# Kernel optimization log

Measured on AMD Instinct MI355X. Metric: run time of the kernel, lower is better.

The kernel has to match this reference:

```python
"""One inference step of a hybrid diffusion / flow-matching backbone (DEPTH layers, shared weights).

Every layer: adaLN-modulated sandwich-normed parallel-head-group token mixer
(MLA attention | chunked spatial-gating MLP | short gated conv, one combined input
projection, one output projection) followed by an adaLN-modulated sandwich-normed
squared-ReLU MLP.

Inputs:
  x_prompt    (BATCH, SEQ, D_MODEL)                  context tokens of new requests
  x_sample    (DEC_BATCH, DEC_SEQ, D_MODEL)          noisy latent tokens (grid, GRID_W columns)
  cache_ckv   (DEC_BATCH, DEPTH, PAST_LEN, KV_LORA)  cached normalised MLA latent of context
  cache_krope (DEC_BATCH, DEPTH, PAST_LEN, QK_ROPE)  cached (unrotated) decoupled rope key of context
  c           (DEC_BATCH, D_MODEL)                   conditioning vector of latent requests
  c_ctx       (D_MODEL,)                             learned constant conditioning of context tokens
  + per-layer weights stacked along a leading DEPTH axis.
Output tuple:
  (y_prompt  (BATCH, SEQ, D_MODEL),
   y_sample  (DEC_BATCH, DEC_SEQ, D_MODEL),
   new_ckv   (BATCH, DEPTH, SEQ, KV_LORA),
   new_krope (BATCH, DEPTH, SEQ, QK_ROPE))
"""
import math
import jax, jax.numpy as jnp
from jax import lax

D_MODEL = 1024
BATCH = 32
SEQ = 256
DEPTH = 4
DEC_BATCH = 4
DEC_SEQ = 1024
PAST_LEN = 512

GRID_W = 64
N_HEADS_A = 4
QK_NOPE = 128
QK_ROPE = 64
V_HEAD = 128
Q_LORA = 384
KV_LORA = 256
WIDTH_A = N_HEADS_A * V_HEAD
ROPE_THETA = 10000.0
WIDTH_B = 256
N_HEADS_B = 4
HEAD_B = WIDTH_B // N_HEADS_B
CHUNK = 128
WIDTH_C = 256
CONV_W = 3
D_FF = 4 * D_MODEL
MIX_WIDTH = WIDTH_A + WIDTH_B + WIDTH_C
IN_SPLITS = (Q_LORA, KV_LORA, QK_ROPE, WIDTH_B, WIDTH_B, WIDTH_C, WIDTH_C, WIDTH_C)
IN_COLS = Q_LORA + KV_LORA + QK_ROPE + 2 * WIDTH_B + 3 * WIDTH_C
N_MOD = 6
EPS = 1e-6


def rmsnorm(x, g):
    xf = x.astype(jnp.float32)
    y = xf * lax.rsqrt(jnp.mean(xf * xf, axis=-1, keepdims=True) + EPS)
    return (y * g.astype(jnp.float32)).astype(x.dtype)


def axial_rope_tables(n_tokens):
    """cos/sin of shape (N, 2, QK_ROPE//4): axis 0 = grid row, axis 1 = grid column."""
    rows = n_tokens // GRID_W
    row = jnp.repeat(jnp.arange(rows, dtype=jnp.float32), GRID_W)
    col = jnp.tile(jnp.arange(GRID_W, dtype=jnp.float32), rows)
    nf = QK_ROPE // 4
    inv = ROPE_THETA ** (-jnp.arange(nf, dtype=jnp.float32) / nf)
    ang = jnp.stack([row[:, None] * inv, col[:, None] * inv], axis=1)
    return jnp.cos(ang), jnp.sin(ang)


def apply_axial_rope(x, cos, sin):
    """x (..., N, QK_ROPE); first half of dims rotated by row, second half by column."""
    xs = x.astype(jnp.float32).reshape(x.shape[:-1] + (2, 2, QK_ROPE // 4))
    x1, x2 = xs[..., 0, :], xs[..., 1, :]
    out = jnp.stack([x1 * cos - x2 * sin, x1 * sin + x2 * cos], axis=-2)
    return out.reshape(x.shape).astype(x.dtype)


def split_projection(z):
    idx, acc = [], 0
    for s in IN_SPLITS[:-1]:
        acc += s
        idx.append(acc)
    return jnp.split(z, idx, axis=-1)


def modulation(cond, w_ada, b_ada):
    """cond (B, D) -> six (B, 1, D) tensors: shift/scale/gate for mixer and for MLP."""
    m = jax.nn.silu(cond) @ w_ada + b_ada
    return jnp.split(m[:, None, :], N_MOD, axis=-1)


def mla_queries(q_c, g_q, w_uq):
    q = jnp.einsum('bnr,rhd->bhnd', rmsnorm(q_c, g_q), w_uq)
    return q[..., :QK_NOPE], q[..., QK_NOPE:]


def mla_keys_values(ckv, w_ukv):
    kv = jnp.einsum('blr,rhd->bhld', ckv, w_ukv)
    return kv[..., :QK_NOPE], kv[..., QK_NOPE:]


def mla_attend(q_nope, q_rope, k_nope, k_rope, v):
    b, _, n, _ = q_nope.shape
    scale = 1.0 / math.sqrt(QK_NOPE + QK_ROPE)
    s = (jnp.einsum('bhnd,bhld->bhnl', q_nope, k_nope)
         + jnp.einsum('bhnd,bld->bhnl', q_rope, k_rope)) * scale
    p = jax.nn.softmax(s.astype(jnp.float32), axis=-1).astype(v.dtype)
    o = jnp.einsum('bhnl,bhld->bnhd', p, v)
    return o.reshape(b, n, WIDTH_A)


def chunk_gmlp(u, v, g_v, w_s, b_s):
    """u * (W_s v + b) with W_s (N_HEADS_B, CHUNK, CHUNK) mixing positions inside each 128-chunk."""
    b, n, _ = v.shape
    vn = rmsnorm(v, g_v).reshape(b, n // CHUNK, CHUNK, N_HEADS_B, HEAD_B)
    mixed = jnp.einsum('hpq,bcqhd->bcphd', w_s, vn) + b_s.T[None, None, :, :, None]
    return u * mixed.reshape(b, n, WIDTH_B)


def short_conv(bg, cg, hh, w_conv):
    """B * centred depthwise width-3 conv(C * h)."""
    n = hh.shape[1]
    z = cg * hh
    pad = CONV_W // 2
    zp = jnp.pad(z, ((0, 0), (pad, pad), (0, 0)))
    y = zp[:, 0:n] * w_conv[0]
    for k in range(1, CONV_W):
        y = y + zp[:, k:k + n] * w_conv[k]
    return bg * y


def trunk_layer(x, cond, ctx_ckv, ctx_krope, rope,
                w_ada, b_ada, g_pre_mix, w_in, g_q, w_uq, g_kv, w_ukv,
                g_v, w_s, b_s, w_conv, w_out, g_post_mix,
                g_pre_ffn, w_ff1, w_ff2, g_post_ffn):
    """Context mode when ctx_ckv is None (no position, attend to self only);
    latent mode otherwise (axial rope, one softmax over cached context keys + latent keys)."""
    sh1, sc1, ga1, sh2, sc2, ga2 = modulation(cond, w_ada, b_ada)
    h = rmsnorm(x, g_pre_mix) * (1.0 + sc1) + sh1
    q_c, ckv_raw, kr, u, v, bg, cg, hh = split_projection(h @ w_in)
    u = jax.nn.gelu(u)
    v = jax.nn.gelu(v)
    ckv = rmsnorm(ckv_raw, g_kv)
    q_nope, q_rope = mla_queries(q_c, g_q, w_uq)
    k_nope, v_a = mla_keys_values(ckv, w_ukv)
    if ctx_ckv is None:
        o_a = mla_attend(q_nope, q_rope, k_nope, kr, v_a)
    else:
        cos, sin = rope
        q_rope = apply_axial_rope(q_rope, cos, sin)
        kr_lat = apply_axial_rope(kr, cos, sin)
        kc_nope, vc = mla_keys_values(ctx_ckv, w_ukv)
        o_a = mla_attend(q_nope, q_rope,
                         jnp.concatenate([kc_nope, k_nope], axis=2),
                         jnp.concatenate([ctx_krope, kr_lat], axis=1),
                         jnp.concatenate([vc, v_a], axis=2))
    o_b = chunk_gmlp(u, v, g_v, w_s, b_s)
    o_c = short_conv(bg, cg, hh, w_conv)
    mix = jnp.concatenate([o_a, o_b, o_c], axis=-1) @ w_out
    x = x + ga1 * rmsnorm(mix, g_post_mix)
    h2 = rmsnorm(x, g_pre_ffn) * (1.0 + sc2) + sh2
    f = jnp.square(jax.nn.relu(h2 @ w_ff1)) @ w_ff2
    x = x + ga2 * rmsnorm(f, g_post_ffn)
    return x, ckv, kr


def setup_inputs(seed: int = 0) -> dict:
    key = jax.random.key(seed)
    ks = jax.random.split(key, 24)
    f32 = jnp.float32

    def nrm(k, shape, scale):
        return jax.random.normal(k, shape, f32) * scale

    def gain(k, shape):
        return 1.0 + 0.02 * jax.random.normal(k, shape, f32)

    return {
        "x_prompt": nrm(ks[0], (BATCH, SEQ, D_MODEL), 1.0),
        "x_sample": nrm(ks[1], (DEC_BATCH, DEC_SEQ, D_MODEL), 1.0),
        "cache_ckv": nrm(ks[2], (DEC_BATCH, DEPTH, PAST_LEN, KV_LORA), 1.0),
        "cache_krope": nrm(ks[3], (DEC_BATCH, DEPTH, PAST_LEN, QK_ROPE), 1.0),
        "c": nrm(ks[4], (DEC_BATCH, D_MODEL), 1.0),
        "c_ctx": nrm(ks[5], (D_MODEL,), 1.0),
        "w_ada": nrm(ks[6], (DEPTH, D_MODEL, N_MOD * D_MODEL), 0.5 * D_MODEL ** -0.5),
        "b_ada": nrm(ks[7], (DEPTH, N_MOD * D_MODEL), 0.02),
        "g_pre_mix": gain(ks[8], (DEPTH, D_MODEL)),
        "w_in": nrm(ks[9], (DEPTH, D_MODEL, IN_COLS), D_MODEL ** -0.5),
        "g_q": gain(ks[10], (DEPTH, Q_LORA)),
        "w_uq": nrm(ks[11], (DEPTH, Q_LORA, N_HEADS_A, QK_NOPE + QK_ROPE), Q_LORA ** -0.5),
        "g_kv": gain(ks[12], (DEPTH, KV_LORA)),
        "w_ukv": nrm(ks[13], (DEPTH, KV_LORA, N_HEADS_A, QK_NOPE + V_HEAD), KV_LORA ** -0.5),
        "g_v": gain(ks[14], (DEPTH, WIDTH_B)),
        "w_s": nrm(ks[15], (DEPTH, N_HEADS_B, CHUNK, CHUNK), CHUNK ** -0.5),
        "b_s": 1.0 + nrm(ks[16], (DEPTH, N_HEADS_B, CHUNK), 0.02),
        "w_conv": nrm(ks[17], (DEPTH, CONV_W, WIDTH_C), CONV_W ** -0.5),
        "w_out": nrm(ks[18], (DEPTH, MIX_WIDTH, D_MODEL), MIX_WIDTH ** -0.5),
        "g_post_mix": gain(ks[19], (DEPTH, D_MODEL)),
        "g_pre_ffn": gain(ks[20], (DEPTH, D_MODEL)),
        "w_ff1": nrm(ks[21], (DEPTH, D_MODEL, D_FF), D_MODEL ** -0.5),
        "w_ff2": nrm(ks[22], (DEPTH, D_FF, D_MODEL), D_FF ** -0.5),
        "g_post_ffn": gain(ks[23], (DEPTH, D_MODEL)),
    }


def reference(x_prompt, x_sample, cache_ckv, cache_krope, c, c_ctx,
              w_ada, b_ada, g_pre_mix, w_in, g_q, w_uq, g_kv, w_ukv,
              g_v, w_s, b_s, w_conv, w_out, g_post_mix,
              g_pre_ffn, w_ff1, w_ff2, g_post_ffn):
    rope = axial_rope_tables(x_sample.shape[1])
    cond_ctx = c_ctx[None, :]
    xp, xs = x_prompt, x_sample
    ckv_list, kr_list = [], []
    for l in range(DEPTH):
        layer_w = (w_ada[l], b_ada[l], g_pre_mix[l], w_in[l], g_q[l], w_uq[l], g_kv[l], w_ukv[l],
                   g_v[l], w_s[l], b_s[l], w_conv[l], w_out[l], g_post_mix[l],
                   g_pre_ffn[l], w_ff1[l], w_ff2[l], g_post_ffn[l])
        xp, ckv_l, kr_l = trunk_layer(xp, cond_ctx, None, None, None, *layer_w)
        ckv_list.append(ckv_l)
        kr_list.append(kr_l)
        xs, _, _ = trunk_layer(xs, c, cache_ckv[:, l], cache_krope[:, l], rope, *layer_w)
    new_ckv = jnp.stack(ckv_list, axis=1)
    new_krope = jnp.stack(kr_list, axis=1)
    return (xp, xs, new_ckv, new_krope)
```

## Files before the change

kernel.hip:

```cpp
#include <hip/hip_runtime.h>
#include <hip/hip_cooperative_groups.h>
#include <cstdio>
namespace cg = cooperative_groups;

#ifndef MK_PER_PHASE
#define MK_PER_PHASE 0
#endif

#ifndef PROBE_DUP
#define PROBE_DUP -1
#endif
#define LAS __attribute__((address_space(3)))
typedef unsigned short bf16;
typedef short bf16x8 __attribute__((ext_vector_type(8)));
typedef float f32x2 __attribute__((ext_vector_type(2)));
typedef float f32x4 __attribute__((ext_vector_type(4)));
typedef float f32x16 __attribute__((ext_vector_type(16)));
typedef unsigned u32x2 __attribute__((ext_vector_type(2)));
typedef unsigned u32x4 __attribute__((ext_vector_type(4)));

constexpr int DM = 1024, NTOK_P = 8192, NTOK_S = 4096, NTOK = 12288, NROWKV = 14336;
constexpr int DEPTH = 4, INC = 1984, DFF = 4096;
constexpr int ZQ = 0, ZCKV = 384, ZKR = 640, ZU = 704, ZV = 960, ZBG = 1216, ZCG = 1472, ZHH = 1728;
constexpr float EPS = 1e-6f;
// ... 270 lines not shown
        for (int bj = 0; bj < 2; ++bj) {
            const int g0 = u.pn * 256 + bj * 128 + wc * 32, within0 = g0 % 192; const bool isrope = within0 >= 128; const int a = (within0 - 128) >> 5;
#pragma unroll
            for (int ai = 0; ai < 2; ++ai)
#pragma unroll
                for (int m = 0; m < 4; ++m) { const int row = row0 + ai * 128 + m * 16;
                    f32x4 x1 = acc[ai][bj][m][0], x2 = acc[ai][bj][m][1];
                    if (sample && isrope) { const int ntok = (row - NTOK_P) & 1023;
                        const f32x4 cs = *(const f32x4*)(ropec + ntok * 32 + a * 16 + 4 * fq), sn = *(const f32x4*)(ropes + ntok * 32 + a * 16 + 4 * fq);
                        const f32x4 o1 = x1 * cs - x2 * sn, o2 = x1 * sn + x2 * cs; x1 = o1; x2 = o2; }
                    x1 = x1 * QSCALE; x2 = x2 * QSCALE;
                    bf16* p = Q + (size_t)row * 768 + g0 + 4 * fq;
                    *(u32x2*)p = pk4(x1); *(u32x2*)(p + 16) = pk4(x2); asm volatile("" ::: "memory"); }
        }
    }
};
struct EpiKV {
    static constexpr bool PERM = false;
    bf16* KN; bf16* VTP; bf16* VTS;
    __device__ __forceinline__ void operator()(const f32x4 (&acc)[2][2][4][2], const pg8::Unit& u, int wr, int wc, int, int) const {
        const int ln = fresh_lane(), fr = ln & 15, fq = ln >> 4;
        const int h = u.pn, pm = u.pm;
        bf16* vt; int keys, keybase;
        if (pm < 32) { vt = VTP + (size_t)((pm * 4 + h) * 128) * 256; keys = 256; keybase = 0; }
        else if (pm < 48) { const int b = (pm - 32) >> 2; vt = VTS + (size_t)((b * 4 + h) * 128) * 1536; keys = 1536; keybase = 512 + ((pm - 32) & 3) * 256; }
        else { const int b = (pm - 48) >> 1; vt = VTS + (size_t)((b * 4 + h) * 128) * 1536; keys = 1536; keybase = ((pm - 48) & 1) * 256; }
#pragma unroll
        for (int ai = 0; ai < 2; ++ai)
#pragma unroll
            for (int m = 0; m < 4; ++m) { const int rloc = wr * 64 + fr + ai * 128 + m * 16;
                bf16* kp = KN + (size_t)(pm * 256 + rloc) * 512 + h * 128 + wc * 32 + 4 * fq;
#pragma unroll
                for (int n = 0; n < 2; ++n) *(u32x2*)(kp + 16 * n) = pk4(acc[ai][0][m][n]);
#pragma unroll
                for (int n = 0; n < 2; ++n) { const f32x4 v = acc[ai][1][m][n]; const u32x2 w = pk4(v);
                    bf16* vp = vt + (size_t)(wc * 32 + 16 * n + 4 * fq) * keys + keybase + rloc;
                    vp[0] = (bf16)(w.x & 0xffffu); vp[keys] = (bf16)(w.x >> 16); vp[2 * keys] = (bf16)(w.y & 0xffffu); vp[3 * keys] = (bf16)(w.y >> 16); }
                asm volatile("" ::: "memory");
            }
    }
};

struct Args {
    const float *x_prompt, *x_sample, *cache_ckv, *cache_krope, *c, *c_ctx, *w_ada, *b_ada, *g_pre_mix, *w_in, *g_q, *w_uq, *g_kv, *w_ukv,
                *g_v, *w_s, *b_s, *w_conv, *w_out, *g_post_mix, *g_pre_ffn, *w_ff1, *w_ff2, *g_post_ffn;
    float* out; unsigned char* ws; int ph_lo, ph_hi;
};

__device__ __forceinline__ void p0_transpose_item(const float* W, int K, int N, bf16* WT, LAS float* scr, int item, int lane, float scale = 1.0f) {
    const int nblk = N / 32, kb = item / nblk, nb = item % nblk, k0 = 64 * kb, n0 = 32 * nb;
#pragma unroll 8
    for (int i = 0; i < 32; ++i) { const int kk = 2 * i + (lane >> 5); scr[kk * 33 + (lane & 31)] = W[(size_t)(k0 + kk) * N + n0 + (lane & 31)]; }
    asm volatile("s_waitcnt lgkmcnt(0)" ::: "memory");
    const int c = lane & 7;
#pragma unroll
    for (int j = 0; j < 4; ++j) { const int n = (lane >> 3) + 8 * j; const LAS float* s = scr + (8 * c) * 33 + n;
        u32x4 o; o.x = cvt_pk_bf16(s[0 * 33] * scale, s[1 * 33] * scale); o.y = cvt_pk_bf16(s[2 * 33] * scale, s[3 * 33] * scale); o.z = cvt_pk_bf16(s[4 * 33] * scale, s[5 * 33] * scale); o.w = cvt_pk_bf16(s[6 * 33] * scale, s[7 * 33] * scale);
        *(u32x4*)(WT + (size_t)(n0 + n) * K + k0 + 8 * c) = o; }
    asm volatile("s_waitcnt lgkmcnt(0)" ::: "memory");
}

__device__ __forceinline__ void convert_layer(const Args& A, LAS unsigned char* lds, int l, int gwi, int nw, int wave, int lane) {
    unsigned char* ws = A.ws;
    LAS float* scr = (LAS float*)(lds + wave * 16384);
    constexpr int I_IN = 16 * 62, I_UQ = 6 * 24, I_UKV = 4 * 32, I_OUT = 16 * 32, I_F1 = 16 * 128, I_F2 = 64 * 32, I_L = I_IN + I_UQ + I_UKV + I_OUT + I_F1 + I_F2;
    for (int it = gwi; it < I_L; it += nw) {
        int r = it;
        if (r < I_IN) { p0_transpose_item(A.w_in + (size_t)l * 1024 * INC, 1024, INC, (bf16*)(ws + WS_WIN) + (size_t)l * 2048 * 1024, scr, r, lane); continue; } r -= I_IN;
        if (r < I_UQ) { p0_transpose_item(A.w_uq + (size_t)l * 384 * 768, 384, 768, (bf16*)(ws + WS_WUQ) + (size_t)l * 768 * 384, scr, r, lane, QSCALE); continue; } r -= I_UQ;
        if (r < I_UKV) { p0_transpose_item(A.w_ukv + (size_t)l * 256 * 1024, 256, 1024, (bf16*)(ws + WS_WUKV) + (size_t)l * 1024 * 256, scr, r, lane); continue; } r -= I_UKV;
        if (r < I_OUT) { p0_transpose_item(A.w_out + (size_t)l * 1024 * 1024, 1024, 1024, (bf16*)(ws + WS_WOUT) + (size_t)l * 1024 * 1024, scr, r, lane); continue; } r -= I_OUT;
        if (r < I_F1) { p0_transpose_item(A.w_ff1 + (size_t)l * 1024 * 4096, 1024, 4096, (bf16*)(ws + WS_WFF1) + (size_t)l * 4096 * 1024, scr, r, lane); continue; } r -= I_F1;
        p0_transpose_item(A.w_ff2 + (size_t)l * 4096 * 1024, 4096, 1024, (bf16*)(ws + WS_WFF2) + (size_t)l * 1024 * 4096, scr, r, lane);
    }
}

__device__ __forceinline__ void phase_prologue(const Args& A, LAS unsigned char* lds, int wave) {
    const int lane = fresh_lane(), tid = wave * 64 + lane;
    unsigned char* ws = A.ws;
    const int bid = blockIdx.x, G = gridDim.x;
    { const int gt = bid * 512 + tid;
      if (gt < 32768) { const int n = gt >> 5, a = (gt >> 4) & 1, f = gt & 15; const int pos = a == 0 ? (n >> 6) : (n & 63);
          double inv = 1.0; for (int i = 0; i < f; ++i) inv *= 0.5623413251903491;
          double rev = (double)pos * inv * 0.15915494309189535; rev -= floor(rev);
          const float rf = (float)rev;
          ((float*)(ws + WS_ROPE))[gt] = __builtin_amdgcn_cosf(rf); ((float*)(ws + WS_ROPE))[32768 + gt] = __builtin_amdgcn_sinf(rf); } }
    for (int it = bid; it < 192; it += G) {
        const int l = it / 48, cgp = it % 48;
        LAS float* sl = (LAS float*)lds;
        for (int i = tid; i < 5120; i += 512) { const int ci = i >> 10, k = i & 1023; const float v = ci == 0 ? A.c_ctx[k] : A.c[(ci - 1) * 1024 + k]; sl[i] = v / (1.0f + __expf(-v)); }
        __syncthreads();
        float a0[5], a1[5];
#pragma unroll
        for (int ci = 0; ci < 5; ++ci) { a0[ci] = 0.f; a1[ci] = 0.f; }
        const float* wp = A.w_ada + ((size_t)l * 1024 + wave * 128) * 6144 + cgp * 128 + 2 * lane;
#pragma unroll 8
        for (int kk = 0; kk < 128; ++kk) { const f32x2 wv = *(const f32x2*)(wp + (size_t)kk * 6144); const int k = wave * 128 + kk;
#pragma unroll
            for (int ci = 0; ci < 5; ++ci) { const float s = sl[ci * 1024 + k]; a0[ci] += s * wv.x; a1[ci] += s * wv.y; } }
        LAS float* part = (LAS float*)(lds + 32768);
#pragma unroll
        for (int ci = 0; ci < 5; ++ci) { part[(wave * 5 + ci) * 128 + 2 * lane] = a0[ci]; part[(wave * 5 + ci) * 128 + 2 * lane + 1] = a1[ci]; }
        __syncthreads();
        for (int i = tid; i < 640; i += 512) { const int ci = i >> 7, col = i & 127; float s = 0.f;
#pragma unroll
            for (int w = 0; w < 8; ++w) s += part[(w * 5 + ci) * 128 + col];
            const int gcol = cgp * 128 + col; ((float*)(ws + WS_MOD))[(l * 5 + ci) * 6144 + gcol] = s + A.b_ada[l * 6144 + gcol]; }
        __syncthreads();
    }
    convert_layer(A, lds, 0, bid * 8 + wave, G * 8, wave, lane);
}

__device__ __forceinline__ int cond_of_row(int r) { return r < NTOK_P ? 0 : 1 + ((r - NTOK_P) >> 10); }

__device__ __forceinline__ void norm_mod_store(const f32x4 (&v)[4], const LAS float* g, const LAS float* sc, const LAS float* sh, bf16* hrow, int lane) {
    float ss = 0.f;
#pragma unroll
    for (int j = 0; j < 4; ++j) ss += sumsq4(v[j]);
    const float rstd = 1.0f / sqrtf(wave_sum(ss, lane) * (1.0f / 1024.0f) + EPS);
#pragma unroll
    for (int j = 0; j < 4; ++j) { const int idx = 4 * lane + 256 * j;
        const f32x4 gg = *(const LAS f32x4*)(g + idx), s1 = *(const LAS f32x4*)(sc + idx), s0 = *(const LAS f32x4*)(sh + idx);
        const f32x4 o = v[j] * rstd * gg * (1.0f + s1) + s0;
        *(u32x2*)(hrow + idx) = pk4(o); }
}
__device__ __forceinline__ const float* x_in_row(const Args& A, int r) { return r < NTOK_P ? A.x_prompt + (size_t)r * 1024 : A.x_sample + (size_t)(r - NTOK_P) * 1024; }
__device__ __forceinline__ void fill_vec(LAS float* dst, const float* src, int tid) { if (tid < 256) *(LAS f32x4*)(dst + 4 * tid) = *(const f32x4*)(src + 4 * tid); }

__device__ __forceinline__ void phase_pre(const Args& A, LAS unsigned char* lds, int lane, int wave) {
    const int gw = blockIdx.x * 8 + wave, NGW = gridDim.x * 8;
    const float* mod = (const float*)(A.ws + WS_MOD); bf16* H = (bf16*)(A.ws + WS_H);
    LAS float* P = (LAS float*)lds;
    { const int t2 = (wave & 3) * 64 + lane, hv = wave >> 2;
      for (int v = hv; v < 11; v += 2) { const float* src = v == 0 ? A.g_pre_mix : (v <= 5 ? mod + (size_t)(v - 1) * 6144 + 1024 : mod + (size_t)(v - 6) * 6144);
          const int slot = v == 0 ? 1 : (v <= 5 ? 7 + (v - 1) : 12 + (v - 6));
          *(LAS f32x4*)(P + slot * 1024 + 4 * t2) = *(const f32x4*)(src + 4 * t2); } }
    __syncthreads();
    for (int r0 = gw; r0 < NTOK; r0 += 2 * NGW) {
        f32x4 v[2][4];
#pragma unroll
        for (int u = 0; u < 2; ++u) { const float* xr = x_in_row(A, r0 + u * NGW);
#pragma unroll
            for (int j = 0; j < 4; ++j) v[u][j] = __builtin_nontemporal_load((const f32x4*)(xr + 4 * lane + 256 * j)); }
#pragma unroll
        for (int u = 0; u < 2; ++u) { const int r = r0 + u * NGW, ci = cond_of_row(r);
            norm_mod_store(v[u], P + 1024, P + (7 + ci) * 1024, P + (12 + ci) * 1024, H + (size_t)r * 1024, lane); }
    }
    __syncthreads();
}

__device__ __forceinline__ void phase_post(const Args& A, int l, int which, LAS unsigned char* lds, int lane, int wave) {
    const int gw = blockIdx.x * 8 + wave, NGW = gridDim.x * 8;
    const float* mod = (const float*)(A.ws + WS_MOD); bf16* H = (bf16*)(A.ws + WS_H); const bf16* MIX = (const bf16*)(A.ws + WS_MIX);
    const bool first = (l == 0 && which == 0), has_h = (which == 0) || (l < DEPTH - 1);
    LAS float* P = (LAS float*)lds;
    { const int t2 = (wave & 3) * 64 + lane, hv = wave >> 2;
      const int l2 = which == 0 ? l : l + 1;
      for (int v = hv; v < 17; v += 2) { const float* src;
          if (v == 0) src = (which == 0 ? A.g_post_mix : A.g_post_ffn) + l * 1024;
          else if (v == 1) src = which == 0 ? A.g_pre_ffn + l * 1024 : A.g_pre_mix + (l2 < DEPTH ? l2 : l) * 1024;
          else if (v < 7) src = mod + (size_t)(l * 5 + (v - 2)) * 6144 + (which == 0 ? 2048 : 5120);
          else if (v < 12) src = mod + (size_t)((l2 < DEPTH ? l2 : l) * 5 + (v - 7)) * 6144 + (which == 0 ? 4096 : 1024);
          else src = mod + (size_t)((l2 < DEPTH ? l2 : l) * 5 + (v - 12)) * 6144 + (which == 0 ? 3072 : 0);
          *(LAS f32x4*)(P + v * 1024 + 4 * t2) = *(const f32x4*)(src + 4 * t2); } }
    __syncthreads();
    for (int r0 = gw; r0 < NTOK; r0 += 2 * NGW) {
        f32x4 v[2][4], t[2][4];
#pragma unroll
        for (int u = 0; u < 2; ++u) { const int r = r0 + u * NGW;
            const float* xr = first ? x_in_row(A, r) : A.out + (size_t)r * 1024; const bf16* tr = MIX + (size_t)r * 1024;
#pragma unroll
            for (int j = 0; j < 4; ++j) { v[u][j] = __builtin_nontemporal_load((const f32x4*)(xr + 4 * lane + 256 * j)); t[u][j] = ld4bf_nt(tr + 4 * lane + 256 * j); } }
#pragma unroll
        for (int u = 0; u < 2; ++u) { const int r = r0 + u * NGW; const LAS float* ga = P + (2 + cond_of_row(r)) * 1024;
            float ss = 0.f;
#pragma unroll
            for (int j = 0; j < 4; ++j) ss += sumsq4(t[u][j]);
            const float rstd = 1.0f / sqrtf(wave_sum(ss, lane) * (1.0f / 1024.0f) + EPS);
#pragma unroll
            for (int j = 0; j < 4; ++j) { const int idx = 4 * lane + 256 * j;
                const f32x4 gg = *(const LAS f32x4*)(P + idx), gv = *(const LAS f32x4*)(ga + idx);
                v[u][j] = v[u][j] + gv * (t[u][j] * rstd * gg);
                __builtin_nontemporal_store(v[u][j], (f32x4*)(A.out + (size_t)r * 1024 + idx)); } }
        if (has_h) {
#pragma unroll
            for (int u = 0; u < 2; ++u) { const int r = r0 + u * NGW, ci = cond_of_row(r);
                norm_mod_store(v[u], P + 1024, P + (7 + ci) * 1024, P + (12 + ci) * 1024, H + (size_t)r * 1024, lane); } }
    }
    __syncthreads();
}

__device__ __forceinline__ void phase_split(const Args& A, int l, int lane, int wave) {
    const int gw = blockIdx.x * 8 + wave, NGW = gridDim.x * 8;
    unsigned char* ws = A.ws;
    const bf16* Z = (const bf16*)(ws + WS_Z);
    bf16* QN = (bf16*)(ws + WS_QN); bf16* CKVN = (bf16*)(ws + WS_CKVN); bf16* KRB = (bf16*)(ws + WS_KRB); bf16* UG = (bf16*)(ws + WS_UG); bf16* VN = (bf16*)(ws + WS_VN);
    bf16* CC = (bf16*)(ws + WS_CONCAT);
    const float* ropec = (const float*)(ws + WS_ROPE); const float* ropes = ropec + 32768;
    float* out_ckv = A.out + (size_t)NTOK * 1024; float* out_kr = out_ckv + (size_t)32 * 4 * 256 * 256;
    for (int idx = gw; idx < 2048; idx += NGW) { const int r = NTOK + idx, b = idx >> 9, j = idx & 511;
        const f32x4 cv = *(const f32x4*)(A.cache_ckv + ((size_t)(b * 4 + l) * 512 + j) * 256 + 4 * lane);
        const float kv = A.cache_krope[((size_t)(b * 4 + l) * 512 + j) * 64 + lane];
        *(u32x2*)(CKVN + (size_t)r * 256 + 4 * lane) = pk4(cv);
        KRB[(size_t)r * 64 + lane] = (bf16)(cvt_pk_bf16(kv, 0.f) & 0xffffu); }
    const f32x4 gkv = *(const f32x4*)(A.g_kv + l * 256 + 4 * lane), gvv = *(const f32x4*)(A.g_v + l * 256 + 4 * lane);
    const float* wcp = A.w_conv + (size_t)l * 3 * 256 + 4 * lane;
    const f32x4 wc0 = *(const f32x4*)(wcp), wc1 = *(const f32x4*)(wcp + 256), wc2 = *(const f32x4*)(wcp + 512);
    f32x2 gq[3];
#pragma unroll
    for (int j = 0; j < 3; ++j) gq[j] = *(const f32x2*)(A.g_q + l * 384 + 2 * lane + 128 * j);
    for (int r0 = gw; r0 < NTOK; r0 += 2 * NGW) {
        f32x2 q[2][3]; f32x4 cv[2], uu[2], vv[2], bg[2], zc[2], zm[2], zp[2]; float kr[2], cs[2], sn[2];
#pragma unroll
        for (int u = 0; u < 2; ++u) { const int r = r0 + u * NGW; const bf16* z = Z + (size_t)r * INC;
            const bool prompt = r < NTOK_P; const int n = prompt ? (r & 255) : ((r - NTOK_P) & 1023), len = prompt ? 256 : 1024;
#pragma unroll
            for (int j = 0; j < 3; ++j) q[u][j] = ld2bf(z + ZQ + 2 * lane + 128 * j);
            cv[u] = ld4bf(z + ZCKV + 4 * lane); kr[u] = ld1bf(z + ZKR + lane);
            uu[u] = ld4bf(z + ZU + 4 * lane); vv[u] = ld4bf(z + ZV + 4 * lane); bg[u] = ld4bf(z + ZBG + 4 * lane);
            zc[u] = ld4bf(z + ZCG + 4 * lane) * ld4bf(z + ZHH + 4 * lane);
            zm[u] = (f32x4){0.f, 0.f, 0.f, 0.f}; zp[u] = zm[u];
            if (n > 0) zm[u] = ld4bf(z - INC + ZCG + 4 * lane) * ld4bf(z - INC + ZHH + 4 * lane);
            if (n < len - 1) zp[u] = ld4bf(z + INC + ZCG + 4 * lane) * ld4bf(z + INC + ZHH + 4 * lane);
            cs[u] = 1.f; sn[u] = 0.f;
            if (!prompt) { const int a = lane >> 5, f = lane & 15; cs[u] = ropec[n * 32 + a * 16 + f]; sn[u] = ropes[n * 32 + a * 16 + f]; } }
#pragma unroll
        for (int u = 0; u < 2; ++u) { const int r = r0 + u * NGW; const bool prompt = r < NTOK_P; const int n = prompt ? (r & 255) : ((r - NTOK_P) & 1023);
            { float ss = 0.f;
#pragma unroll
              for (int j = 0; j < 3; ++j) ss += q[u][j].x * q[u][j].x + q[u][j].y * q[u][j].y;
              const float rstd = 1.0f / sqrtf(wave_sum(ss, lane) * (1.0f / 384.0f) + EPS);
#pragma unroll
              for (int j = 0; j < 3; ++j) *(unsigned*)(QN + (size_t)r * 384 + 2 * lane + 128 * j) = cvt_pk_bf16(q[u][j].x * rstd * gq[j].x, q[u][j].y * rstd * gq[j].y); }
            { const float rstd = 1.0f / sqrtf(wave_sum(sumsq4(cv[u]), lane) * (1.0f / 256.0f) + EPS);
              const f32x4 c2 = cv[u] * rstd * gkv;
              if (prompt) __builtin_nontemporal_store(c2, (f32x4*)(out_ckv + ((size_t)((r >> 8) * 4 + l) * 256 + n) * 256 + 4 * lane));
              *(u32x2*)(CKVN + (size_t)r * 256 + 4 * lane) = pk4(c2); }
            { float k2 = kr[u];
              if (prompt) __builtin_nontemporal_store(k2, out_kr + ((size_t)((r >> 8) * 4 + l) * 256 + n) * 64 + lane);
              else { const float partner = shx(k2, 16, lane); const int p = (lane >> 4) & 1;
                  k2 = p == 0 ? k2 * cs[u] - partner * sn[u] : partner * sn[u] + k2 * cs[u]; }
              KRB[(size_t)r * 64 + lane] = (bf16)(cvt_pk_bf16(k2, 0.f) & 0xffffu); }
            *(u32x2*)(UG + (size_t)r * 256 + 4 * lane) = pk4(gelu4(uu[u]));
            { f32x4 v = gelu4(vv[u]);
              const float rstd = 1.0f / sqrtf(wave_sum(sumsq4(v), lane) * (1.0f / 256.0f) + EPS);
              *(u32x2*)(VN + (size_t)r * 256 + 4 * lane) = pk4(v * rstd * gvv); }
            { const f32x4 y = zm[u] * wc0 + zc[u] * wc1 + zp[u] * wc2;
              *(u32x2*)(CC + (size_t)r * 1024 + 768 + 4 * lane) = pk4(bg[u] * y); }
        }
    }
}

#define MFMA32(a, b, c) __builtin_amdgcn_mfma_f32_32x32x16_bf16((a), (b), (c), 0, 0, 0)
constexpr int AT_KROW = 400, AT_VROW = 144, AT_KBYTES = 64 * AT_KROW, AT_STAGE = AT_KBYTES + 128 * AT_VROW;
__device__ __forceinline__ void attn_store_tile(const f32x16& ot, float inv, bf16* crow  , int t, int hh) {
#pragma unroll
    for (int g = 0; g < 4; ++g) { u32x2 w; w.x = cvt_pk_bf16(ot[4 * g] * inv, ot[4 * g + 1] * inv); w.y = cvt_pk_bf16(ot[4 * g + 2] * inv, ot[4 * g + 3] * inv);
        *(u32x2*)(crow + 32 * t + 8 * g + 4 * hh) = w; }
}

__device__ __forceinline__ void phase_mixer(const Args& A, int l, LAS unsigned char* lds, int lane_in, int wave) {
    unsigned char* ws = A.ws;
    const bf16* Q = (const bf16*)(ws + WS_Q); const bf16* KN = (const bf16*)(ws + WS_KNOPE); const bf16* KRB = (const bf16*)(ws + WS_KRB);
    const bf16* VTP = (const bf16*)(ws + WS_VTP); const bf16* VTS = (const bf16*)(ws + WS_VTS);
    const bf16* UG = (const bf16*)(ws + WS_UG); const bf16* VN = (const bf16*)(ws + WS_VN);
    bf16* CC = (bf16*)(ws + WS_CONCAT);
    for (int slot = 0; ; ++slot) {
        int it;
        if (gridDim.x == 256) {
            if (slot == 0) it = blockIdx.x; else if (slot == 1 && blockIdx.x >= 128 && blockIdx.x < 224) it = 256 + (int)blockIdx.x - 128; else break;
        } else { it = (int)blockIdx.x + slot * (int)gridDim.x; if (it >= 352) break; }
        int lane = lane_in; asm volatile("" : "+v"(lane));
        const int rho = lane & 31, hh = lane >> 5, tid = wave * 64 + lane;
        if (it < 256) {
            int h, q0, keys, nkeys, split, rowA, rowB; const bf16* vt;
            const bool heavy = it < 128;
            if (heavy) {
                const int xj = it >> 3, pr = 2 * (it & 7) + (xj >> 3), b = pr >> 2, qt = xj & 7; h = pr & 3;
                q0 = NTOK_P + b * 1024 + qt * 128 + (wave & 3) * 32; keys = 1536; nkeys = 1536; split = 512; rowA = NTOK + b * 512; rowB = NTOK_P + b * 1024;
                vt = VTS + (size_t)((b * 4 + h) * 128) * 1536; }
            else { const int i2 = it - 128, b = i2 >> 2; h = i2 & 3; q0 = b * 256 + wave * 32; keys = 256; nkeys = 256; split = 0; rowA = 0; rowB = b * 256;
                vt = VTP + (size_t)((b * 4 + h) * 128) * 256; }
            bf16x8 qf[12];
            { const bf16* qp = Q + (size_t)(q0 + rho) * 768 + h * 192 + 8 * hh;
#pragma unroll
              for (int ks = 0; ks < 12; ++ks) qf[ks] = *(const bf16x8*)(qp + 16 * ks); }
            if (heavy) {
                const float* ropec = (const float*)(ws + WS_ROPE); const int ntok = (q0 + rho - NTOK_P) & 1023;
#pragma unroll
                for (int a = 0; a < 2; ++a) { const float* cp = ropec + ntok * 32 + a * 16 + 8 * hh;
                    const f32x4 c0 = *(const f32x4*)cp, c1 = *(const f32x4*)(cp + 4), s0 = *(const f32x4*)(cp + 32768), s1 = *(const f32x4*)(cp + 32768 + 4);
                    const u32x4 w1 = __builtin_bit_cast(u32x4, qf[8 + 2 * a]), w2 = __builtin_bit_cast(u32x4, qf[9 + 2 * a]); u32x4 r1, r2;
#pragma unroll
                    for (int j = 0; j < 4; ++j) { const float x1l = __uint_as_float(w1[j] << 16), x1h = __uint_as_float(w1[j] & 0xffff0000u), x2l = __uint_as_float(w2[j] << 16), x2h = __uint_as_float(w2[j] & 0xffff0000u);
                        const float cl = j < 2 ? c0[2 * j] : c1[2 * j - 4], ch = j < 2 ? c0[2 * j + 1] : c1[2 * j - 3], sl = j < 2 ? s0[2 * j] : s1[2 * j - 4], sh = j < 2 ? s0[2 * j + 1] : s1[2 * j - 3];
                        r1[j] = cvt_pk_bf16(x1l * cl - x2l * sl, x1h * ch - x2h * sh); r2[j] = cvt_pk_bf16(x1l * sl + x2l * cl, x1h * sh + x2h * ch); }
                    qf[8 + 2 * a] = __builtin_bit_cast(bf16x8, r1); qf[9 + 2 * a] = __builtin_bit_cast(bf16x8, r2); }
            }
            f32x16 o[4];
#pragma unroll
            for (int t = 0; t < 4; ++t)
#pragma unroll
                for (int i = 0; i < 16; ++i) o[t][i] = 0.f;
            float m = -1e30f, lsum = 0.f;
            int kslot[2], kcol[2], vd[2], vc[2];
#pragma unroll
            for (int j = 0; j < 2; ++j) { const int c = tid + 512 * j, kap = c >> 4; kcol[j] = c & 15;
                kslot[j] = (kap & 32) + (kap & 3) + 4 * ((kap >> 4) & 1) + 8 * ((kap >> 2) & 3);
                vd[j] = c >> 3; vc[j] = c & 7; }
            const int rkap = tid >> 3, rc8 = tid & 7, rslot = (rkap & 32) + (rkap & 3) + 4 * ((rkap >> 4) & 1) + 8 * ((rkap >> 2) & 3);
            u32x4 sk[2], sr, sv[2];
#define AT_GLOAD(k0) do { const int rb_ = (k0) < split ? rowA + (k0) : rowB + ((k0) - split); \
                _Pragma("unroll") for (int j = 0; j < 2; ++j) sk[j] = *(const u32x4*)(KN + (size_t)(rb_ + ((tid + 512 * j) >> 4)) * 512 + h * 128 + kcol[j] * 8); \
                sr = *(const u32x4*)(KRB + (size_t)(rb_ + rkap) * 64 + rc8 * 8); \
                _Pragma("unroll") for (int j = 0; j < 2; ++j) sv[j] = *(const u32x4*)(vt + (size_t)vd[j] * keys + (k0) + vc[j] * 8); } while (0)
#define AT_SWRITE(buf) do { LAS unsigned char* sb_ = lds + (buf) * AT_STAGE; \
                _Pragma("unroll") for (int j = 0; j < 2; ++j) *(LAS u32x4*)(sb_ + kslot[j] * AT_KROW + kcol[j] * 16) = sk[j]; \
                *(LAS u32x4*)(sb_ + rslot * AT_KROW + 256 + rc8 * 16) = sr; \
                _Pragma("unroll") for (int j = 0; j < 2; ++j) *(LAS u32x4*)(sb_ + AT_KBYTES + vd[j] * AT_VROW + vc[j] * 16) = sv[j]; } while (0)
            const int ntile = nkeys >> 6;
            const int blk_lo = heavy ? (wave >> 2) : 0, blk_hi = heavy ? blk_lo + 1 : 2;
            AT_GLOAD(0); AT_SWRITE(0);
            __syncthreads();
            for (int tI = 0; tI < ntile; ++tI) {
                if (tI + 1 < ntile) AT_GLOAD((tI + 1) * 64);
                { const LAS unsigned char* sb = lds + (tI & 1) * AT_STAGE;
                for (int blk = blk_lo; blk < blk_hi; ++blk) {
                    const LAS unsigned char* kp = sb + (32 * blk + rho) * AT_KROW + hh * 16;
                    f32x16 sc, scb;
#pragma unroll
                    for (int i = 0; i < 16; ++i) { sc[i] = 0.f; scb[i] = 0.f; }
#pragma unroll
                    for (int ks = 0; ks < 12; ks += 2) { sc = MFMA32(*(const LAS bf16x8*)(kp + ks * 32), qf[ks], sc); scb = MFMA32(*(const LAS bf16x8*)(kp + ks * 32 + 32), qf[ks + 1], scb); }
                    sc = sc + scb;
                    float mx = sc[0];
#pragma unroll
                    for (int i = 1; i < 16; ++i) mx = fmaxf(mx, sc[i]);
                    mx = fmaxf(mx, shx(mx, 32, lane));
                    const float mn = fmaxf(m, mx), alpha = __builtin_amdgcn_exp2f(m - mn);
                    float ps = 0.f;
#pragma unroll
                    for (int i = 0; i < 16; ++i) { sc[i] = __builtin_amdgcn_exp2f(sc[i] - mn); ps += sc[i]; }
                    lsum = lsum * alpha + ps; m = mn;
#pragma unroll
                    for (int t = 0; t < 4; ++t) o[t] = o[t] * alpha;
                    bf16x8 pb[2];
#pragma unroll
                    for (int s2 = 0; s2 < 2; ++s2) { u32x4 w; w.x = cvt_pk_bf16(sc[8 * s2 + 0], sc[8 * s2 + 1]); w.y = cvt_pk_bf16(sc[8 * s2 + 2], sc[8 * s2 + 3]); w.z = cvt_pk_bf16(sc[8 * s2 + 4], sc[8 * s2 + 5]); w.w = cvt_pk_bf16(sc[8 * s2 + 6], sc[8 * s2 + 7]);
                        pb[s2] = __builtin_bit_cast(bf16x8, w); }
                    const LAS unsigned char* vp = sb + AT_KBYTES + rho * AT_VROW + (32 * blk + 16 * hh) * 2;
#pragma unroll
                    for (int t = 0; t < 4; ++t)
#pragma unroll
                        for (int s2 = 0; s2 < 2; ++s2) o[t] = MFMA32(*(const LAS bf16x8*)(vp + 32 * t * AT_VROW + 16 * s2), pb[s2], o[t]);
                }
                }
                if (tI + 1 < ntile) AT_SWRITE((tI + 1) & 1);
                __syncthreads();
            }
#undef AT_GLOAD
#undef AT_SWRITE
            lsum += shx(lsum, 32, lane);
            bf16* crow = CC + (size_t)(q0 + rho) * 1024 + h * 128;
            if (!heavy) { const float inv = 1.0f / lsum;
#pragma unroll
                for (int t = 0; t < 4; ++t) attn_store_tile(o[t], inv, crow, t, hh);
            } else {
                const int half = wave >> 2;
                LAS float* mine = (LAS float*)(lds + wave * 8704);
                LAS const float* theirs = (LAS const float*)(lds + (wave ^ 4) * 8704);
#pragma unroll
                for (int t2 = 0; t2 < 2; ++t2)
#pragma unroll
                    for (int i = 0; i < 16; ++i) mine[(t2 * 16 + i) * 64 + lane] = half == 0 ? o[2 + t2][i] : o[t2][i];
                if (hh == 0) { mine[2048 + rho] = m; mine[2080 + rho] = lsum; }
                __syncthreads();
                const float mp = theirs[2048 + rho], lp = theirs[2080 + rho];
                const float mg = fmaxf(m, mp), wo = __builtin_amdgcn_exp2f(m - mg), wp = __builtin_amdgcn_exp2f(mp - mg);
                const float inv = 1.0f / (wo * lsum + wp * lp);
#pragma unroll
                for (int t2 = 0; t2 < 2; ++t2) { f32x16 acc;
#pragma unroll
                    for (int i = 0; i < 16; ++i) acc[i] = wo * (half == 0 ? o[t2][i] : o[2 + t2][i]) + wp * theirs[(t2 * 16 + i) * 64 + lane];
                    attn_store_tile(acc, inv, crow, half * 2 + t2, hh); }
                __syncthreads();
            }
        } else {
            const int c = it - 256;
            LAS bf16* vnT = (LAS bf16*)lds;
#pragma unroll
            for (int pass = 0; pass < 8; ++pass) { const int u = wave + 8 * pass, qq = (u & 1) * 64 + lane, c8 = (u >> 1) * 8;
                const bf16x8 v = *(const bf16x8*)(VN + (size_t)(c * 128 + qq) * 256 + c8);
#pragma unroll
                for (int j = 0; j < 8; ++j) vnT[(c8 + j) * 136 + qq] = (bf16)v[j]; }
            __syncthreads();
            const int hd = wave & 3, ph = wave >> 2;
#pragma unroll
            for (int pp = 0; pp < 2; ++pp) { const int pt = 2 * ph + pp;
                f32x16 acc[2];
#pragma unroll
                for (int d = 0; d < 2; ++d)
#pragma unroll
                    for (int i = 0; i < 16; ++i) acc[d][i] = 0.f;
                const float* wrow = A.w_s + ((size_t)(l * 4 + hd) * 128 + 32 * pt + rho) * 128 + 8 * hh;
                f32x4 wv[16];
#pragma unroll
                for (int ks = 0; ks < 8; ++ks) { wv[2 * ks] = *(const f32x4*)(wrow + 16 * ks); wv[2 * ks + 1] = *(const f32x4*)(wrow + 16 * ks + 4); }
#pragma unroll
                for (int ks = 0; ks < 8; ++ks) { const f32x4 w0 = wv[2 * ks], w1 = wv[2 * ks + 1];
                    u32x4 w; w.x = cvt_pk_bf16(w0.x, w0.y); w.y = cvt_pk_bf16(w0.z, w0.w); w.z = cvt_pk_bf16(w1.x, w1.y); w.w = cvt_pk_bf16(w1.z, w1.w);
                    const bf16x8 af = __builtin_bit_cast(bf16x8, w);
#pragma unroll
                    for (int d = 0; d < 2; ++d) { const bf16x8 bfr = *(const LAS bf16x8*)(vnT + (hd * 64 + 32 * d + rho) * 136 + 16 * ks + 8 * hh); acc[d] = MFMA32(af, bfr, acc[d]); } }
                float bs[16]; bf16 ugv[2][16];
#pragma unroll
                for (int i = 0; i < 16; ++i) { const int p = 32 * pt + (i & 3) + 8 * (i >> 2) + 4 * hh; bs[i] = A.b_s[(l * 4 + hd) * 128 + p];
#pragma unroll
                    for (int d = 0; d < 2; ++d) ugv[d][i] = UG[((size_t)c * 128 + p) * 256 + hd * 64 + 32 * d + rho]; }
#pragma unroll
                for (int d = 0; d < 2; ++d) { const int col = hd * 64 + 32 * d + rho;
#pragma unroll
                    for (int i = 0; i < 16; ++i) { const int p = 32 * pt + (i & 3) + 8 * (i >> 2) + 4 * hh; const size_t row = (size_t)c * 128 + p;
                        const float mixed = acc[d][i] + bs[i];
                        const float ug = __uint_as_float((unsigned)ugv[d][i] << 16);
                        CC[row * 1024 + 512 + col] = (bf16)(cvt_pk_bf16(ug * mixed, 0.f) & 0xffffu); } }
            }
            __syncthreads();
        }
    }
}

__global__ void __launch_bounds__(512, 2) fwd_megakernel(Args A) {
    extern __shared__ __attribute__((aligned(16))) unsigned char smem[];
    LAS unsigned char* lds = (LAS unsigned char*)smem;
    const int wave0 = __builtin_amdgcn_readfirstlane((int)threadIdx.x >> 6);
    unsigned* const bar = (unsigned*)(A.ws + WS_BAR);
    volatile LAS unsigned* const barst = (volatile LAS unsigned*)(lds + LDS_BARST);
    const unsigned xcc = xb_xcc_id();
    if (wave0 == 0) { const int l0 = fresh_lane(); if (l0 < 2) barst[l0] = 0u; if (l0 == 0 && A.ph_hi - A.ph_lo > 1) (void)xb_add(&bar[XB_XCNT(xcc)], 1u); }
    __syncthreads();
    if (A.ph_lo < 0) cg::this_grid().sync();
    bool dup_done = false; (void)dup_done;
    for (int ph = A.ph_lo; ph < A.ph_hi; ++ph) {
        const int wave = wave0;
#define LANE fresh_lane()
#define TID (wave * 64 + fresh_lane())
        unsigned char* ws = A.ws; asm volatile("" : "+s"(ws));
        if (ph == 0) phase_prologue(A, lds, wave);
        else if (ph == 1) phase_pre(A, lds, LANE, wave);
        else {
            const int l = (ph - 2) / 9, k = (ph - 2) % 9;
            const int G = gridDim.x, bid = blockIdx.x;
            if (k == 0) {
                pg8::Gemm g{(const bf16*)(ws + WS_H), (const bf16*)(ws + WS_WIN) + (size_t)l * 2048 * 1024, NTOK, 2048, 1024}; pg8::StaticOrder S; S.init(NTOK, 2048, G, bid);
                EpiB16<0> E{(bf16*)(ws + WS_Z), INC, INC}; pg8::gemm_phase<EpiB16<0>, pg8::StaticOrder, true>(lds, g, S, E, TID);
            } else if (k == 1) phase_split(A, l, LANE, wave);
            else if (k == 2) {
                { pg8::Gemm g{(const bf16*)(ws + WS_QN), (const bf16*)(ws + WS_WUQ) + (size_t)l * 768 * 384, NTOK, 768, 384}; pg8::StaticOrder S; S.init(NTOK, 768, G, bid);
                  EpiB16<0> E{(bf16*)(ws + WS_Q), 768, 768}; pg8::gemm_phase<EpiB16<0>, pg8::StaticOrder, false>(lds, g, S, E, TID); }
                { pg8::Gemm g{(const bf16*)(ws + WS_CKVN), (const bf16*)(ws + WS_WUKV) + (size_t)l * 1024 * 256, NROWKV, 1024, 256}; pg8::StaticOrder S; S.init(NROWKV, 1024, G, (bid + G - 144 % G) % G);
                  EpiKV E{(bf16*)(ws + WS_KNOPE), (bf16*)(ws + WS_VTP), (bf16*)(ws + WS_VTS)}; pg8::gemm_phase<EpiKV, pg8::StaticOrder, false>(lds, g, S, E, TID); }
            } else if (k == 3) phase_mixer(A, l, lds, LANE, wave);
            else if (k == 4 || k == 7) {
                const bool o = (k == 4);
                pg8::Gemm g{(const bf16*)(ws + (o ? WS_CONCAT : WS_ACT)), o ? (const bf16*)(ws + WS_WOUT) + (size_t)l * 1024 * 1024 : (const bf16*)(ws + WS_WFF2) + (size_t)l * 1024 * 4096, NTOK, 1024, o ? 1024 : 4096};
                pg8::StaticOrder S; S.init(NTOK, 1024, G, bid);
                EpiB16<0> E{(bf16*)(ws + WS_MIX), 1024, 1024}; pg8::gemm_phase<EpiB16<0>, pg8::StaticOrder, true>(lds, g, S, E, TID);
                if (!o && l + 1 < DEPTH) { const int first = G > 192 ? 192 : 0;
                    if (bid >= first) convert_layer(A, lds, l + 1, (bid - first) * 8 + wave, (G - first) * 8, wave, LANE); }
            } else if (k == 5) phase_post(A, l, 0, lds, LANE, wave);
            else if (k == 6) {
                pg8::Gemm g{(const bf16*)(ws + WS_H), (const bf16*)(ws + WS_WFF1) + (size_t)l * 4096 * 1024, NTOK, 4096, 1024}; pg8::StaticOrder S; S.init(NTOK, 4096, G, bid);
                EpiB16<1> E{(bf16*)(ws + WS_ACT), 4096, 4096}; pg8::gemm_phase<EpiB16<1>, pg8::StaticOrder, true>(lds, g, S, E, TID);
            } else phase_post(A, l, 1, lds, LANE, wave);
        }
        if (ph + 1 < A.ph_hi) xcd_barrier(bar, xcc, barst, wave == 0 && fresh_lane() == 0);
#if PROBE_DUP >= 0
        {
            bool again = false;
            if (PROBE_DUP == 100) { if (ph + 1 < A.ph_hi) xcd_barrier(bar, xcc, barst, wave == 0 && fresh_lane() == 0); }
            else if (!dup_done) {
                const int kk = ph >= 2 ? (ph - 2) % 9 : -1;
                if (PROBE_DUP == 50) again = (ph == 0);
                else if (PROBE_DUP == 60) again = (kk == 0 || kk == 2 || kk == 4 || kk == 6 || kk == 7);
                else again = (kk == PROBE_DUP);
            }
            if (again) { dup_done = true; --ph; } else dup_done = false;
        }
#endif
    }
}

constexpr int N_PHASES = 2 + 9 * DEPTH;

extern "C" void kernel_launch(void* const* d_in, const int* in_sizes, int n_in, void* d_out, int out_size, void* d_ws, size_t ws_size, hipStream_t stream) {
    static int grid = 0;
    if (grid == 0) {
        if (n_in != 24 || ws_size < WS_END || in_sizes[9] != DEPTH * 1024 * INC) { fprintf(stderr, "kernel_launch: unexpected problem (n_in %d, ws %zu, w_in %d)\n", n_in, ws_size, n_in > 9 ? in_sizes[9] : -1); grid = -1; return; }
        int dev = 0, cus = 0, per_cu = 0;
        hipGetDevice(&dev); hipDeviceGetAttribute(&cus, hipDeviceAttributeMultiprocessorCount, dev);
        if (hipFuncSetAttribute((const void*)fwd_megakernel, hipFuncAttributeMaxDynamicSharedMemorySize, LDS_BYTES) != hipSuccess) { fprintf(stderr, "kernel_launch: hipFuncSetAttribute failed\n"); grid = -1; return; }
        if (hipOccupancyMaxActiveBlocksPerMultiprocessor(&per_cu, (const void*)fwd_megakernel, 512, LDS_BYTES) != hipSuccess || per_cu < 1) { fprintf(stderr, "kernel_launch: occupancy query says %d\n", per_cu); per_cu = 1; }
        (void)hipGetLastError();
        grid = cus * 1;
        fprintf(stderr, "kernel_launch: grid %d (cus %d, per_cu %d)\n", grid, cus, per_cu);
    }
    if (grid < 0) return;
    if (hipMemsetAsync((char*)d_ws + WS_BAR, 0, 16384, stream) != hipSuccess) { fprintf(stderr, "kernel_launch: memset failed\n"); return; }
    Args a{};
    const float** ap = (const float**)&a;
    for (int i = 0; i < 24; ++i) ap[i] = (const float*)d_in[i];
    a.out = (float*)d_out; a.ws = (unsigned char*)d_ws;
#if MK_PER_PHASE
    for (int ph = 0; ph < N_PHASES; ++ph) { a.ph_lo = ph; a.ph_hi = ph + 1; hipLaunchKernelGGL(fwd_megakernel, dim3(grid), dim3(512), LDS_BYTES, stream, a); }
#else
    a.ph_lo = 0; a.ph_hi = N_PHASES;
    void* args[] = {&a};
    hipError_t e = hipLaunchCooperativeKernel((const void*)fwd_megakernel, dim3(grid), dim3(512), args, LDS_BYTES, stream);
    if (e != hipSuccess) fprintf(stderr, "kernel_launch: cooperative launch failed: %s (grid %d)\n", hipGetErrorString(e), grid);
#endif
}
```

Measured before the change: 1.866 ms.

## Use lazy softmax rescaling and prefetch operands in attention and spatial-gating paths

In the attention inner loop, K and V fragments are loaded from LDS in batches behind scheduling barriers, and the max is folded into the score accumulator init. The running max is only updated when some lane's new max exceeds it by more than a threshold, which skips most exp/rescale work on the output accumulators. The cross-half reduction uses permlane32_swap. In the spatial-gating branch, weight and V loads are issued earlier and the second weight tile is prefetched, so global latency overlaps with conversion and MFMA work. This raises register pressure and relies on the thresholded rescale keeping the exponentials in range.

```diff
diff --git a/kernel.hip b/kernel.hip
--- a/kernel.hip
+++ b/kernel.hip
@@ -596,7 +596,7 @@
             for (int t = 0; t < 4; ++t)
 #pragma unroll
                 for (int i = 0; i < 16; ++i) o[t][i] = 0.f;
-            float m = -1e30f, lsum = 0.f;
+            float m = 0.f, lsum = 0.f; bool fresh = true;
             int kslot[2], kcol[2], vd[2], vc[2];
 #pragma unroll
             for (int j = 0; j < 2; ++j) { const int c = tid + 512 * j, kap = c >> 4; kcol[j] = c & 15;
@@ -621,32 +621,43 @@
                 { const LAS unsigned char* sb = lds + (tI & 1) * AT_STAGE;
                 for (int blk = blk_lo; blk < blk_hi; ++blk) {
                     const LAS unsigned char* kp = sb + (32 * blk + rho) * AT_KROW + hh * 16;
-                    f32x16 sc, scb;
-#pragma unroll
-                    for (int i = 0; i < 16; ++i) { sc[i] = 0.f; scb[i] = 0.f; }
-#pragma unroll
-                    for (int ks = 0; ks < 12; ks += 2) { sc = MFMA32(*(const LAS bf16x8*)(kp + ks * 32), qf[ks], sc); scb = MFMA32(*(const LAS bf16x8*)(kp + ks * 32 + 32), qf[ks + 1], scb); }
-                    sc = sc + scb;
+                    f32x16 sc;
+#pragma unroll
+                    for (int i = 0; i < 16; ++i) sc[i] = -m;
+                    bf16x8 kf[12];
+#pragma unroll
+                    for (int ks = 0; ks < 12; ++ks) kf[ks] = *(const LAS bf16x8*)(kp + ks * 32);
+                    __builtin_amdgcn_sched_barrier(0);
+#pragma unroll
+                    for (int ks = 0; ks < 12; ++ks) sc = MFMA32(kf[ks], qf[ks], sc);
+                    const LAS unsigned char* vp = sb + AT_KBYTES + rho * AT_VROW + (32 * blk + 16 * hh) * 2;
+                    bf16x8 vf[8];
+#pragma unroll
+                    for (int t = 0; t < 4; ++t)
+#pragma unroll
+                        for (int s2 = 0; s2 < 2; ++s2) vf[t * 2 + s2] = *(const LAS bf16x8*)(vp + 32 * t * AT_VROW + 16 * s2);
+                    __builtin_amdgcn_sched_barrier(0);
                     float mx = sc[0];
 #pragma unroll
                     for (int i = 1; i < 16; ++i) mx = fmaxf(mx, sc[i]);
-                    mx = fmaxf(mx, shx(mx, 32, lane));
-                    const float mn = fmaxf(m, mx), alpha = __builtin_amdgcn_exp2f(m - mn);
+                    { const auto rr = __builtin_amdgcn_permlane32_swap(__float_as_uint(mx), __float_as_uint(mx), false, false); mx = fmaxf(__uint_as_float(rr[0]), __uint_as_float(rr[1])); }
+                    if (fresh || __builtin_amdgcn_ballot_w64(mx > 8.0f) != 0ull) { const float delta = fresh ? mx : fmaxf(mx, 0.f), alpha = fresh ? 0.f : __builtin_amdgcn_exp2f(-delta); m += delta; lsum *= alpha; fresh = false;
+#pragma unroll
+                        for (int i = 0; i < 16; ++i) sc[i] -= delta;
+#pragma unroll
+                        for (int t = 0; t < 4; ++t) o[t] = o[t] * alpha; }
                     float ps = 0.f;
 #pragma unroll
-                    for (int i = 0; i < 16; ++i) { sc[i] = __builtin_amdgcn_exp2f(sc[i] - mn); ps += sc[i]; }
-                    lsum = lsum * alpha + ps; m = mn;
-#pragma unroll
-                    for (int t = 0; t < 4; ++t) o[t] = o[t] * alpha;
+                    for (int i = 0; i < 16; ++i) { sc[i] = __builtin_amdgcn_exp2f(sc[i]); ps += sc[i]; }
+                    lsum += ps;
                     bf16x8 pb[2];
 #pragma unroll
                     for (int s2 = 0; s2 < 2; ++s2) { u32x4 w; w.x = cvt_pk_bf16(sc[8 * s2 + 0], sc[8 * s2 + 1]); w.y = cvt_pk_bf16(sc[8 * s2 + 2], sc[8 * s2 + 3]); w.z = cvt_pk_bf16(sc[8 * s2 + 4], sc[8 * s2 + 5]); w.w = cvt_pk_bf16(sc[8 * s2 + 6], sc[8 * s2 + 7]);
                         pb[s2] = __builtin_bit_cast(bf16x8, w); }
-                    const LAS unsigned char* vp = sb + AT_KBYTES + rho * AT_VROW + (32 * blk + 16 * hh) * 2;
-#pragma unroll
-                    for (int t = 0; t < 4; ++t)
-#pragma unroll
-                        for (int s2 = 0; s2 < 2; ++s2) o[t] = MFMA32(*(const LAS bf16x8*)(vp + 32 * t * AT_VROW + 16 * s2), pb[s2], o[t]);
+#pragma unroll
+                    for (int s2 = 0; s2 < 2; ++s2)
+#pragma unroll
+                        for (int t = 0; t < 4; ++t) o[t] = MFMA32(vf[t * 2 + s2], pb[s2], o[t]);
                 }
                 }
                 if (tI + 1 < ntile) AT_SWRITE((tI + 1) & 1);
@@ -681,36 +692,43 @@
             }
         } else {
             const int c = it - 256;
+            const int hd = wave & 3, ph = wave >> 2;
+            const float* wbase = A.w_s + ((size_t)(l * 4 + hd) * 128 + 64 * ph + rho) * 128 + 8 * hh;
+            f32x4 wva[16], wvb[16];
+#pragma unroll
+            for (int ks = 0; ks < 8; ++ks) { wva[2 * ks] = *(const f32x4*)(wbase + 16 * ks); wva[2 * ks + 1] = *(const f32x4*)(wbase + 16 * ks + 4); }
             LAS bf16* vnT = (LAS bf16*)lds;
-#pragma unroll
-            for (int pass = 0; pass < 8; ++pass) { const int u = wave + 8 * pass, qq = (u & 1) * 64 + lane, c8 = (u >> 1) * 8;
-                const bf16x8 v = *(const bf16x8*)(VN + (size_t)(c * 128 + qq) * 256 + c8);
-#pragma unroll
-                for (int j = 0; j < 8; ++j) vnT[(c8 + j) * 136 + qq] = (bf16)v[j]; }
+            { bf16x8 vv[8];
+#pragma unroll
+              for (int pass = 0; pass < 8; ++pass) { const int u = wave + 8 * pass, qq = (u & 1) * 64 + lane, c8 = (u >> 1) * 8; vv[pass] = *(const bf16x8*)(VN + (size_t)(c * 128 + qq) * 256 + c8); }
+#pragma unroll
+              for (int pass = 0; pass < 8; ++pass) { const int u = wave + 8 * pass, qq = (u & 1) * 64 + lane, c8 = (u >> 1) * 8;
+#pragma unroll
+                for (int j = 0; j < 8; ++j) vnT[(c8 + j) * 136 + qq] = (bf16)vv[pass][j]; } }
             __syncthreads();
-            const int hd = wave & 3, ph = wave >> 2;
 #pragma unroll
             for (int pp = 0; pp < 2; ++pp) { const int pt = 2 * ph + pp;
+                bf16x8 af[8];
+#pragma unroll
+                for (int ks = 0; ks < 8; ++ks) { const f32x4 w0 = pp == 0 ? wva[2 * ks] : wvb[2 * ks], w1 = pp == 0 ? wva[2 * ks + 1] : wvb[2 * ks + 1];
+                    u32x4 w; w.x = cvt_pk_bf16(w0.x, w0.y); w.y = cvt_pk_bf16(w0.z, w0.w); w.z = cvt_pk_bf16(w1.x, w1.y); w.w = cvt_pk_bf16(w1.z, w1.w); af[ks] = __builtin_bit_cast(bf16x8, w); }
+                if (pp == 0) {
+#pragma unroll
+                    for (int ks = 0; ks < 8; ++ks) { wvb[2 * ks] = *(const f32x4*)(wbase + 32 * 128 + 16 * ks); wvb[2 * ks + 1] = *(const f32x4*)(wbase + 32 * 128 + 16 * ks + 4); } }
+                float bs[16]; bf16 ugv[2][16];
+#pragma unroll
+                for (int i = 0; i < 16; ++i) { const int p = 32 * pt + (i & 3) + 8 * (i >> 2) + 4 * hh; bs[i] = A.b_s[(l * 4 + hd) * 128 + p];
+#pragma unroll
+                    for (int d = 0; d < 2; ++d) ugv[d][i] = UG[((size_t)c * 128 + p) * 256 + hd * 64 + 32 * d + rho]; }
                 f32x16 acc[2];
 #pragma unroll
                 for (int d = 0; d < 2; ++d)
 #pragma unroll
                     for (int i = 0; i < 16; ++i) acc[d][i] = 0.f;
-                const float* wrow = A.w_s + ((size_t)(l * 4 + hd) * 128 + 32 * pt + rho) * 128 + 8 * hh;
-                f32x4 wv[16];
-#pragma unroll
-                for (int ks = 0; ks < 8; ++ks) { wv[2 * ks] = *(const f32x4*)(wrow + 16 * ks); wv[2 * ks + 1] = *(const f32x4*)(wrow + 16 * ks + 4); }
-#pragma unroll
-                for (int ks = 0; ks < 8; ++ks) { const f32x4 w0 = wv[2 * ks], w1 = wv[2 * ks + 1];
-                    u32x4 w; w.x = cvt_pk_bf16(w0.x, w0.y); w.y = cvt_pk_bf16(w0.z, w0.w); w.z = cvt_pk_bf16(w1.x, w1.y); w.w = cvt_pk_bf16(w1.z, w1.w);
-                    const bf16x8 af = __builtin_bit_cast(bf16x8, w);
-#pragma unroll
-                    for (int d = 0; d < 2; ++d) { const bf16x8 bfr = *(const LAS bf16x8*)(vnT + (hd * 64 + 32 * d + rho) * 136 + 16 * ks + 8 * hh); acc[d] = MFMA32(af, bfr, acc[d]); } }
-                float bs[16]; bf16 ugv[2][16];
-#pragma unroll
-                for (int i = 0; i < 16; ++i) { const int p = 32 * pt + (i & 3) + 8 * (i >> 2) + 4 * hh; bs[i] = A.b_s[(l * 4 + hd) * 128 + p];
-#pragma unroll
-                    for (int d = 0; d < 2; ++d) ugv[d][i] = UG[((size_t)c * 128 + p) * 256 + hd * 64 + 32 * d + rho]; }
+#pragma unroll
+                for (int ks = 0; ks < 8; ++ks)
+#pragma unroll
+                    for (int d = 0; d < 2; ++d) { const bf16x8 bfr = *(const LAS bf16x8*)(vnT + (hd * 64 + 32 * d + rho) * 136 + 16 * ks + 8 * hh); acc[d] = MFMA32(af[ks], bfr, acc[d]); }
 #pragma unroll
                 for (int d = 0; d < 2; ++d) { const int col = hd * 64 + 32 * d + rho;
 #pragma unroll
```

After: 1.841 ms. About the same (-1.3%).
